# Performance work log

Measured on AMD Instinct MI355X. Metric: run time of the kernel, lower is better.

The kernel has to match this reference:

```python
import math
import numpy as np
import jax
import jax.numpy as jnp
from jax import lax

D_MODEL = 1024
BATCH = 16
SEQ = 256
DEPTH = 2
DEC_BATCH = 4
DEC_SEQ = 1024

GRID_W = 64
D_MIX = D_MODEL // 2
D_FF = ((8 * D_MODEL // 3) + 127) // 128 * 128
N_MOD = 9
SSD_P = 64
SSD_H = D_MIX // SSD_P
SSD_N = 64
SSD_G = 2
SSD_CONV = 3
SSD_CHUNK = 64
SSD_XBC = D_MIX + 2 * SSD_G * SSD_N
SSD_COLS = D_MIX + SSD_XBC + 2 * SSD_H
GLA_H = 4
GLA_DK = D_MIX // 2 // GLA_H
GLA_DV = D_MIX // GLA_H
GLA_LR = 16
GLA_GATE_NORM = 16.0
GLA_CHUNK = 64
GLA_COLS = 2 * GLA_H * GLA_DK + 2 * D_MIX + 2 * GLA_LR
RW_N = 64
RW_H = D_MIX // RW_N
RW_LW = 64
RW_LA = 64
RW_LG = 128
RW_COLS = 3 * D_MIX + 2 * RW_LW + RW_LA + RW_LG
GATE_COLS = 3 * D_MODEL
N_IN = SSD_COLS + GLA_COLS + RW_COLS + GATE_COLS
RMS_EPS = 1e-6
RW_GN_EPS = 64e-5


def _split(x, sizes):
    return jnp.split(x, np.cumsum(sizes)[:-1].tolist(), axis=-1)


def _rev(t):
    return jnp.flip(t, axis=1)


def rmsnorm(x, g):
    xf = x.astype(jnp.float32)
    y = xf * lax.rsqrt(jnp.mean(xf * xf, axis=-1, keepdims=True) + RMS_EPS)
    return (y * g.astype(jnp.float32)).astype(x.dtype)


def modulate(h, shift, scale):
    return h * (1 + scale) + shift


def swiglu(h, wg, wu, wd):
    return (jax.nn.silu(h @ wg) * (h @ wu)) @ wd


def grid_pos_embed(rows, cols, dim):
    quarter = dim // 4
    omega = 1.0 / (10000.0 ** (jnp.arange(quarter, dtype=jnp.float32) / quarter))
    er = jnp.arange(rows, dtype=jnp.float32)[:, None] * omega
    ec = jnp.arange(cols, dtype=jnp.float32)[:, None] * omega
    er = jnp.concatenate([jnp.sin(er), jnp.cos(er)], axis=-1)
    ec = jnp.concatenate([jnp.sin(ec), jnp.cos(ec)], axis=-1)
    emb = jnp.concatenate([jnp.broadcast_to(er[:, None], (rows, cols, dim // 2)),
                           jnp.broadcast_to(ec[None], (rows, cols, dim // 2))], axis=-1)
    return emb.reshape(rows * cols, dim)


def segsum(x):
    T = x.shape[-1]
    xr = jnp.broadcast_to(x[..., None], x.shape + (T,))
    xr = jnp.where(jnp.tril(jnp.ones((T, T), bool), -1), xr, 0.0)
    ss = jnp.cumsum(xr, axis=-2)
    return jnp.where(jnp.tril(jnp.ones((T, T), bool)), ss, -jnp.inf)


def centred_conv(x, w, b):
    K = w.shape[0]
    half = K // 2
    L = x.shape[1]
    xp = jnp.pad(x, ((0, 0), (half, half), (0, 0)))
    out = b + xp[:, 0:L] * w[0]
    for i in range(1, K):
        out = out + xp[:, i:i + L] * w[i]
    return out


def centred_shift_mix(p, mu):
    zero = jnp.zeros_like(p[:, :1])
    prev = jnp.concatenate([zero, p[:, :-1]], axis=1)
    nxt = jnp.concatenate([p[:, 1:], zero], axis=1)
    return p + (0.5 * (prev + nxt) - p) * mu


def ssd_chunked(X, Adt, Bm, Cm, S0):
    b, l, H, P = X.shape
    dt = X.dtype
    G = Bm.shape[2]
    J = H // G
    N = Bm.shape[3]
    nc = l // SSD_CHUNK
    Xc = X.reshape(b, nc, SSD_CHUNK, G, J, P)
    Bc = Bm.reshape(b, nc, SSD_CHUNK, G, N)
    Cc = Cm.reshape(b, nc, SSD_CHUNK, G, N)
    A = Adt.astype(jnp.float32).reshape(b, nc, SSD_CHUNK, G, J).transpose(0, 3, 4, 1, 2)
    A_cs = jnp.cumsum(A, axis=-1)
    Lmat = jnp.exp(segsum(A))
    Y_diag = jnp.einsum('bclgn,bcsgn,bgjcls,bcsgjp->bclgjp', Cc, Bc, Lmat, Xc)
    decay_states = jnp.exp(A_cs[..., -1:] - A_cs)
    states = jnp.einsum('bcsgn,bgjcs,bcsgjp->bcgjpn', Bc, decay_states, Xc)
    S0r = S0.reshape(b, G, J, P, N).astype(states.dtype)
    states = jnp.concatenate([S0r[:, None], states], axis=1)
    chunk_end = jnp.pad(A_cs[..., -1], ((0, 0), (0, 0), (0, 0), (1, 0)))
    decay_chunk = jnp.exp(segsum(chunk_end))
    new_states = jnp.einsum('bgjzc,bcgjpn->bzgjpn', decay_chunk, states)
    S_in, S_fin = new_states[:, :-1], new_states[:, -1]
    Y_off = jnp.einsum('bclgn,bcgjpn,bgjcl->bclgjp', Cc, S_in, jnp.exp(A_cs))
    Y = (Y_diag + Y_off).reshape(b, l, H, P)
    return Y.astype(dt), S_fin.reshape(b, H, P, N).astype(dt)


def gla_chunked(q, k, v, lg, S0):
    b, l, h, dk = q.shape
    dv = v.shape[-1]
    dt = q.dtype
    C = GLA_CHUNK
    nc = l // C
    f32 = jnp.float32
    qc = q.astype(f32).reshape(b, nc, C, h, dk)
    kc = k.astype(f32).reshape(b, nc, C, h, dk)
    vc = v.astype(f32).reshape(b, nc, C, h, dv)
    bc = jnp.cumsum(lg.astype(f32).reshape(b, nc, C, h, dk), axis=2)
    causal = jnp.tril(jnp.ones((C, C), bool))[None, None, :, :, None, None]
    diff = bc[:, :, :, None] - bc[:, :, None, :]
    decay = jnp.exp(jnp.where(causal, diff, -jnp.inf))
    A = jnp.einsum('bnthk,bnshk,bntshk->bnhts', qc, kc, decay)
    o_intra = jnp.einsum('bnhts,bnshv->bnthv', A, vc)
    last = bc[:, :, -1]
    q_dec = qc * jnp.exp(bc)
    k_dec = kc * jnp.exp(last[:, :, None] - bc)
    kv = jnp.einsum('bnshk,bnshv->bnhkv', k_dec, vc)

    def step(S, inp):
        dec, kv_n = inp
        return dec[..., None] * S + kv_n, S

    S_fin, S_in = lax.scan(step, S0.astype(f32), (jnp.moveaxis(jnp.exp(last), 1, 0), jnp.moveaxis(kv, 1, 0)))
    S_in = jnp.moveaxis(S_in, 0, 1)
    o_inter = jnp.einsum('bnthk,bnhkv->bnthv', q_dec, S_in)
    o = (o_intra + o_inter).reshape(b, l, h, dv)
    return o.astype(dt), S_fin.astype(dt)


def rwkv_scan(r, w, k, v, kk, a, S0, reverse):
    def step(S, inp):
        r_t, w_t, k_t, v_t, kk_t, a_t = inp
        Skk = jnp.einsum('bhvk,bhk->bhv', S, kk_t)
        S = S * w_t[:, :, None, :] - Skk[..., None] * (kk_t * a_t)[:, :, None, :] + v_t[..., None] * k_t[:, :, None, :]
        return S, jnp.einsum('bhvk,bhk->bhv', S, r_t)

    xs = tuple(jnp.moveaxis(t, 1, 0) for t in (r, w, k, v, kk, a))
    S_fin, o = lax.scan(step, S0.astype(jnp.float32), xs, reverse=reverse)
    return jnp.moveaxis(o, 0, 1), S_fin


def ssd_branch(p, st, lp):
    b, L, _ = p.shape
    z, xbc, dt_raw = _split(p, [D_MIX, SSD_XBC, 2 * SSD_H])
    xbc = jax.nn.silu(centred_conv(xbc, lp['ssd_conv_w'], lp['ssd_conv_b']))
    xs, bm, cm = _split(xbc, [D_MIX, SSD_G * SSD_N, SSD_G * SSD_N])
    xs = xs.reshape(b, L, SSD_H, SSD_P)
    bm = bm.reshape(b, L, SSD_G, SSD_N)
    cm = cm.reshape(b, L, SSD_G, SSD_N)
    dt = jax.nn.softplus((dt_raw.reshape(b, L, 2, SSD_H) + lp['ssd_dt_bias']).astype(jnp.float32))
    a = -jnp.exp(lp['ssd_A_log'].astype(jnp.float32))
    y = xs * (lp['ssd_D'][0] + lp['ssd_D'][1])[:, None]
    finals = []
    for d in range(2):
        xd = (xs * dt[:, :, d, :, None]).astype(xs.dtype)
        ad = dt[:, :, d] * a[d]
        if d == 0:
            yd, sd = ssd_chunked(xd, ad, bm, cm, st[:, 0])
        else:
            yd, sd = ssd_chunked(_rev(xd), _rev(ad), _rev(bm), _rev(cm), st[:, 1])
            yd = _rev(yd)
        y = y + yd
        finals.append(sd)
    y = rmsnorm(y.reshape(b, L, D_MIX) * jax.nn.silu(z), lp['ssd_norm'])
    return y @ lp['w_ssd_o'], jnp.stack(finals, axis=1)


def gla_branch(p, st, lp):
    b, L, _ = p.shape
    q, k, v, g, lr = _split(p, [GLA_H * GLA_DK, GLA_H * GLA_DK, D_MIX, D_MIX, 2 * GLA_LR])
    q = q.reshape(b, L, GLA_H, GLA_DK) * (GLA_DK ** -0.5)
    k = k.reshape(b, L, GLA_H, GLA_DK)
    v = v.reshape(b, L, GLA_H, GLA_DV)
    lr = lr.reshape(b, L, 2, GLA_LR)
    outs = []
    finals = []
    for d in range(2):
        lg = jax.nn.log_sigmoid((lr[:, :, d] @ lp['gla_gk_w'][d] + lp['gla_gk_b'][d]).astype(jnp.float32)) / GLA_GATE_NORM
        lg = lg.reshape(b, L, GLA_H, GLA_DK)
        if d == 0:
            od, sd = gla_chunked(q, k, v, lg, st[:, 0])
        else:
            od, sd = gla_chunked(_rev(q), _rev(k), _rev(v), _rev(lg), st[:, 1])
            od = _rev(od)
        outs.append(od)
        finals.append(sd)
    o = rmsnorm(outs[0] + outs[1], lp['gla_norm']).reshape(b, L, D_MIX) * jax.nn.silu(g)
    return o @ lp['w_gla_o'], jnp.stack(finals, axis=1)


def rwkv_branch(p, st, lp):
    b, L, _ = p.shape
    f32 = jnp.float32
    p = centred_shift_mix(p, lp['rw_mu'])
    r, k, v, wlr, alr, glr = _split(p, [D_MIX, D_MIX, D_MIX, 2 * RW_LW, RW_LA, RW_LG])
    a = jax.nn.sigmoid((lp['rw_a0'] + alr @ lp['rw_a2']).astype(f32))
    g = jax.nn.sigmoid(glr) @ lp['rw_g2']

    def hd(t):
        return t.reshape(b, L, RW_H, RW_N)

    r, k, v, a = hd(r.astype(f32)), hd(k.astype(f32)), hd(v.astype(f32)), hd(a)
# ... rest of the reference not shown
```

## Files before the change

kernel.hip:

```cpp
#include <hip/hip_runtime.h>
#include <hip/hip_cooperative_groups.h>
#include <cstdio>
namespace cg = cooperative_groups;
namespace pg8 {
#define PG8_LAS __attribute__((address_space(3)))
typedef unsigned short bf16_t;
typedef short bf16x8 __attribute__((ext_vector_type(8)));
typedef float f32x4 __attribute__((ext_vector_type(4)));
typedef unsigned u32x4 __attribute__((ext_vector_type(4)));
constexpr int BM = 256, BK = 64, HALF = 128, HTB = HALF * BK * 2  , STAGE_BYTES = 8 * HTB, NXCD = 8, WGM = 8;

__host__ __device__ __forceinline__ int lds_byte(int r, int c) { const int st = (r >> 4) * 2 + (c >> 5), rr = r & 15, cc = c & 31, ob = rr * 64 + cc * 2; return st * 1024 + (ob ^ (((ob >> 9) & 1) << 5)); }
__host__ __device__ __forceinline__ void stage_rc(int b, int& R, int& C) { const int st = b / 1024, sb = b % 1024, swz = sb ^ (((sb >> 9) & 1) << 5); R = (st >> 1) * 16 + swz / 64; C = (st & 1) * 32 + (swz % 64) / 2; }
__host__ __device__ __forceinline__ int perm32(int rho) { const int n = rho >> 4, i = rho & 15; return 8 * (i >> 2) + 4 * n + (i & 3); }

struct Unit { int pm, pn; };
struct Gemm { const bf16_t* A; const bf16_t* Bt; int M, N, K, ld, nreal; size_t asl, bsl; };

struct StaticOrder {
    int nM, nN, nwg, G, c;
    __host__ __device__ void init(int M, int N, int G_, int c_) { nM = M / BM; nN = N / BM; nwg = nM * nN; G = G_; c = c_; }
    __host__ __device__ bool next(int i, Unit& u) const {
        const long L = (long)i * G + c; if (L >= nwg) return false;
        int wgid = (int)L; { const int q = nwg / NXCD, r = nwg % NXCD, xcd = wgid % NXCD, off = wgid / NXCD; wgid = (xcd < r ? xcd * (q + 1) : r * (q + 1) + (xcd - r) * q) + off; }
// ... 302 lines not shown
    for (int i = c.bid * NT + c.tid; i < NSM * KSM; i += c.G * NT) {
        const int n = i / KSM, k = i % KSM; float v = 0.f;
        if (n < 512) { if (k < 64) v = w2[k * 512 + n]; }
        else if (n < 1024) { if (k >= 64 && k < 128) v = w2[64 * 512 + (k - 64) * 512 + (n - 512)]; }
        else if (n < 1536) { if (k >= 128 && k < 192) v = a2[(k - 128) * 512 + (n - 1024)]; }
        else if (n < 2048) { if (k >= 192 && k < 320) v = g2[(k - 192) * 512 + (n - 1536)]; }
        else if (n < 2304) { if (k >= 320 && k < 336) v = gk[(k - 320) * 256 + (n - 2048)]; }
        else { if (k >= 336 && k < 352) v = gk[16 * 256 + (k - 336) * 256 + (n - 2304)]; }
        c.WSM_()[i] = f2bf(v);
    }
}

__device__ void phase_init(const Ctx& c) {
    const float* xp = c.in[0]; const float* xs = c.in[1];
    for (int i = c.bid * NT + c.tid; i < T * D / 4; i += c.G * NT) {
        const int r = i >> 8, c4 = (i & 255) * 4;
        f32x4 v;
        if (r < 4096) v = *(const f32x4*)(xp + (size_t)r * D + c4);
        else {
            v = *(const f32x4*)(xs + (size_t)(r - 4096) * D + c4);
            const int t = (r - 4096) & 1023, gr = t >> 6, gc = t & 63;
#pragma unroll
            for (int j = 0; j < 4; ++j) { const int cc = c4 + j, seg = cc >> 8, ii = cc & 255;
                const float omega = __expf(-(float)ii * (9.210340371976184f / 256.0f)); const float ang = (float)(seg < 2 ? gr : gc) * omega;
                v[j] += (seg & 1) ? __cosf(ang) : __sinf(ang); }
        }
        *(f32x4*)(c.X_() + (size_t)r * D + c4) = v;
    }
    LAS float* sc = (LAS float*)c.lds;
    LAS float* red = sc + 5 * 1024;
    for (int i = c.tid; i < 5 * 1024; i += NT) { const int cd = i >> 10, k = i & 1023; const float x = cd == 0 ? c.in[6][k] : c.in[5][(cd - 1) * 1024 + k]; sc[i] = siluf_(x); }
    __syncthreads();
    for (int it = c.bid; it < 288; it += c.G) {
        const int l = it / 144, n0 = (it % 144) * 64, c4 = (c.tid & 15) * 4, kg = c.tid >> 4;
        const float* w = c.in[8] + (size_t)l * 1024 * 9216 + n0 + c4;
        f32x4 a0 = (f32x4){0.f, 0.f, 0.f, 0.f}, a1 = a0, a2 = a0, a3 = a0, a4 = a0;
#pragma unroll 8
        for (int k = kg * 32; k < kg * 32 + 32; ++k) { const f32x4 wv = *(const f32x4*)(w + (size_t)k * 9216); a0 += wv * sc[k]; a1 += wv * sc[1024 + k]; a2 += wv * sc[2048 + k]; a3 += wv * sc[3072 + k]; a4 += wv * sc[4096 + k]; }
        *(LAS f32x4*)(red + (kg * 5 + 0) * 64 + c4) = a0; *(LAS f32x4*)(red + (kg * 5 + 1) * 64 + c4) = a1; *(LAS f32x4*)(red + (kg * 5 + 2) * 64 + c4) = a2; *(LAS f32x4*)(red + (kg * 5 + 3) * 64 + c4) = a3; *(LAS f32x4*)(red + (kg * 5 + 4) * 64 + c4) = a4;
        __syncthreads();
        if (c.tid < 320) { const int cd = c.tid >> 6, cl = c.tid & 63; float s = c.in[9][l * 9216 + n0 + cl];
#pragma unroll
            for (int g = 0; g < 32; ++g) s += red[(g * 5 + cd) * 64 + cl];
            c.ADA_()[(l * 5 + cd) * 9216 + n0 + cl] = s; }
        __syncthreads();
    }
}

__device__ void phase_norm(const Ctx& c, int l, int which, bool addP) {
    const bf16_t* P = c.OUTS_();
    const float* g = c.in[7] + (l * 3 + which) * 1024;
    for (int r = c.gw; r < T; r += c.NW) {
        float* xr = c.X_() + (size_t)r * D; f32x4 v[4]; float ss = 0.f;
#pragma unroll
        for (int j = 0; j < 4; ++j) { v[j] = *(const f32x4*)(xr + (c.lane + 64 * j) * 4); if (addP) { const u32x2 pw = *(const u32x2*)(P + (size_t)r * D + (c.lane + 64 * j) * 4), pv = *(const u32x2*)(P + (size_t)T * D + (size_t)r * D + (c.lane + 64 * j) * 4); v[j] = v[j] + ((f32x4){bflo(pw.x), bfhi(pw.x), bflo(pw.y), bfhi(pw.y)} + (f32x4){bflo(pv.x), bfhi(pv.x), bflo(pv.y), bfhi(pv.y)}); *(f32x4*)(xr + (c.lane + 64 * j) * 4) = v[j]; } ss += v[j][0] * v[j][0] + v[j][1] * v[j][1] + v[j][2] * v[j][2] + v[j][3] * v[j][3]; }
        ss = wave_sum(ss, c.lane); const float rs = rsqrtf(ss * (1.0f / 1024.0f) + 1e-6f);
        const float* sh = c.ADA_() + (l * 5 + cond_of_row(r)) * 9216 + (which * 3) * 1024; const float* scl = sh + 1024;
#pragma unroll
        for (int j = 0; j < 4; ++j) { const int cc = (c.lane + 64 * j) * 4; const f32x4 gg = *(const f32x4*)(g + cc), s1 = *(const f32x4*)(scl + cc), s0 = *(const f32x4*)(sh + cc);
            const f32x4 o = v[j] * rs * gg * (s1 + 1.0f) + s0; u32x2 w; w.x = cvt_pk_bf16(o[0], o[1]); w.y = cvt_pk_bf16(o[2], o[3]); *(u32x2*)(c.H_() + (size_t)r * D + cc) = w; }
    }
}
__device__ void phase_final_norm(const Ctx& c) {
    const float* g = c.in[38]; const bf16_t* P = c.OUTS_();
    for (int r = c.gw; r < T; r += c.NW) {
        float* xr = c.X_() + (size_t)r * D; f32x4 v[4]; float ss = 0.f;
#pragma unroll
        for (int j = 0; j < 4; ++j) { const u32x2 pw = *(const u32x2*)(P + (size_t)r * D + (c.lane + 64 * j) * 4), pv = *(const u32x2*)(P + (size_t)T * D + (size_t)r * D + (c.lane + 64 * j) * 4); v[j] = *(const f32x4*)(xr + (c.lane + 64 * j) * 4) + ((f32x4){bflo(pw.x), bfhi(pw.x), bflo(pw.y), bfhi(pw.y)} + (f32x4){bflo(pv.x), bfhi(pv.x), bflo(pv.y), bfhi(pv.y)}); ss += v[j][0] * v[j][0] + v[j][1] * v[j][1] + v[j][2] * v[j][2] + v[j][3] * v[j][3]; }
        ss = wave_sum(ss, c.lane); const float rs = rsqrtf(ss * (1.0f / 1024.0f) + 1e-6f);
#pragma unroll
        for (int j = 0; j < 4; ++j) { const int cc = (c.lane + 64 * j) * 4; *(f32x4*)(xr + cc) = v[j] * rs * *(const f32x4*)(g + cc); }
    }
}

struct EpiGU { static constexpr bool PERM = true, AFTER_DRAIN = false; bf16_t* O;
    __device__ __forceinline__ void operator()(const f32x4 (&acc)[2][2][4][2], const pg8::Unit& u, int wr, int wc, int fr, int fq) const {
// ... 107 lines not shown
    const float* mu = c.in[25] + l * 1856; const float* rkk = c.in[31] + l * 512; const float* gkw = c.in[21] + l * 2 * 16 * 256; const float* gkb = c.in[22] + l * 512;
    const int lane = c.lane;
    for (int r = c.gw; r < T; r += c.NW) {
        int t, L; if (r < 4096) { t = r & 255; L = 256; } else { t = (r - 4096) & 1023; L = 1024; }
        const bool hp = t > 0, hn = t < L - 1;
        const bf16_t* p0 = c.PROJ_() + (size_t)r * NPROJ; const bf16_t* pm = hp ? p0 - NPROJ : p0; const bf16_t* pn = hn ? p0 + NPROJ : p0;
        const float fp = hp ? 1.f : 0.f, fn = hn ? 1.f : 0.f;
#pragma unroll
        for (int it = 0; it < 2; ++it) { const int g = lane + 64 * it; if (g < 96) { const int cc = g * 8; float x0[8], xm[8], xn[8], w0[8], w1[8], w2[8], bb[8], o[8];
            unpack8(*(const u32x4*)(p0 + 512 + cc), x0); unpack8(*(const u32x4*)(pm + 512 + cc), xm); unpack8(*(const u32x4*)(pn + 512 + cc), xn);
            ldf8(cw + cc, w0); ldf8(cw + 768 + cc, w1); ldf8(cw + 1536 + cc, w2); ldf8(cb + cc, bb);
#pragma unroll
            for (int j = 0; j < 8; ++j) o[j] = siluf_(bb[j] + w0[j] * xm[j] * fp + w1[j] * x0[j] + w2[j] * xn[j] * fn);
            *(u32x4*)(c.XBC_() + (size_t)r * 768 + cc) = pack8(o); } }
        if (lane < 16) c.DT_()[r * 16 + lane] = softplusf_(bf2f(p0[1280 + lane]) + dtb[lane]);
#pragma unroll
        for (int it = 0; it < 4; ++it) { const int g = lane + 64 * it; if (g < 232) { const int cc = g * 8; float x0[8], xm[8], xn[8], m8[8], o[8];
            unpack8(*(const u32x4*)(p0 + C_RW + cc), x0); unpack8(*(const u32x4*)(pm + C_RW + cc), xm); unpack8(*(const u32x4*)(pn + C_RW + cc), xn); ldf8(mu + cc, m8);
#pragma unroll
            for (int j = 0; j < 8; ++j) o[j] = x0[j] + (0.5f * (xm[j] * fp + xn[j] * fn) - x0[j]) * m8[j];
            if (it == 0) *(u32x4*)(c.RWR_() + (size_t)r * 512 + cc) = pack8(o);
            else if (it == 1) { const int ck = cc - 512; *(u32x4*)(c.RWK_() + (size_t)r * 512 + ck) = pack8(o); float kw[8], kq[8]; ldf8(rkk + ck, kw); float ss = 0.f;
#pragma unroll
                for (int j = 0; j < 8; ++j) { kq[j] = o[j] * kw[j]; ss += kq[j] * kq[j]; }
                ss = dred8(ss); const float inv = 1.0f / fmaxf(sqrtf(ss), 1e-12f);
#pragma unroll
                for (int j = 0; j < 8; ++j) kq[j] *= inv;
                *(u32x4*)(c.RWKK_() + (size_t)r * 512 + ck) = pack8(kq); }
            else if (it == 2) *(u32x4*)(c.RWV_() + (size_t)r * 512 + (cc - 1024)) = pack8(o);
            else { const int cl = cc - 1536;
#pragma unroll
                for (int j = 0; j < 8; ++j) { const float e2 = __expf(2.0f * o[j]); const float th = 1.0f - 2.0f / (1.0f + e2); const float sg = sigmoidf_(o[j]); o[j] = cl < 128 ? th : (cl < 192 ? o[j] : sg); }
                *(u32x4*)(c.LOWA_() + (size_t)r * KSM + cl) = pack8(o); } } }
        if (lane < 8) *(u32x4*)(c.LOWA_() + (size_t)r * KSM + 320 + lane * 8) = (u32x4){0u, 0u, 0u, 0u};
        {
            const int d = lane >> 5, cg = lane & 31; const float* gwp = gkw + d * 16 * 256 + cg * 8; float lr[16], acc[8];
            unpack8(*(const u32x4*)(p0 + C_GLA + 1536 + d * 16), lr); unpack8(*(const u32x4*)(p0 + C_GLA + 1536 + d * 16 + 8), lr + 8); ldf8(gkb + d * 256 + cg * 8, acc);
#pragma unroll
            for (int i = 0; i < 16; ++i) { float w[8]; ldf8(gwp + i * 256, w);
#pragma unroll
                for (int j = 0; j < 8; ++j) acc[j] += lr[i] * w[j]; }
#pragma unroll
            for (int j = 0; j < 8; ++j) acc[j] = 1.0f - __expf(softplusf_(-acc[j]) * (-1.0f / 16.0f));
            *(u32x4*)(c.SMALL_() + (size_t)r * NSM + 2048 + d * 256 + cg * 8) = pack8(acc); }
    }
}

struct SeqInfo { int L, row0, b, ctx; };
__device__ __forceinline__ SeqInfo seq_info(int s) { SeqInfo q; if (s < 16) { q.L = 256; q.row0 = s * 256; q.b = s; q.ctx = 1; } else { q.L = 1024; q.row0 = 4096 + (s - 16) * 1024; q.b = s - 16; q.ctx = 0; } return q; }

#ifndef PF_SSD
#define PF_SSD 8
#endif
#ifndef PF_GLA
#define PF_GLA 4
#endif
#ifndef PF_RW
#define PF_RW 2
#endif
__device__ __forceinline__ u32x4 ldu16(const bf16_t* ub, unsigned lo) { return *(const u32x4*)((const char*)ub + lo); }
__device__ __forceinline__ bf16_t ldu2(const bf16_t* ub, unsigned lo) { return *(const bf16_t*)((const char*)ub + lo); }
__device__ __forceinline__ float sel8(const float (&y)[8], int k) { float v = y[0]; v = k == 1 ? y[1] : v; v = k == 2 ? y[2] : v; v = k == 3 ? y[3] : v; v = k == 4 ? y[4] : v; v = k == 5 ? y[5] : v; v = k == 6 ? y[6] : v; v = k == 7 ? y[7] : v; return v; }

constexpr int REC = 336;
__device__ __forceinline__ void st8(LAS float* p, const u32x4 w) { float f[8]; unpack8(w, f); *(LAS f32x4*)p = (f32x4){f[0], f[1], f[2], f[3]}; *(LAS f32x4*)(p + 4) = (f32x4){f[4], f[5], f[6], f[7]}; }
__device__ __forceinline__ void ld8(const LAS float* p, float* f) { const f32x4 a = *(const LAS f32x4*)p, b = *(const LAS f32x4*)(p + 4); f[0] = a[0]; f[1] = a[1]; f[2] = a[2]; f[3] = a[3]; f[4] = b[0]; f[5] = b[1]; f[6] = b[2]; f[7] = b[3]; }

__device__ void scan_ssd(const Ctx& c, int l, int s, int dir, int hs) {
    const SeqInfo q = seq_info(s); const int h = hs >> 3, rg = hs & 7, lane = c.lane, r = lane >> 3, p = rg * 8 + r, np = lane & 7, g = h >> 2;
    float S[8];
    if (!q.ctx) { const float* st = c.in[2] + ((((size_t)q.b * 2 + l) * 2 + dir) * 8 + h) * 4096 + p * 64 + np * 8; const f32x4 a = *(const f32x4*)st, b = *(const f32x4*)(st + 4);
        S[0] = a[0]; S[1] = a[1]; S[2] = a[2]; S[3] = a[3]; S[4] = b[0]; S[5] = b[1]; S[6] = b[2]; S[7] = b[3]; }
    else {
#pragma unroll
        for (int j = 0; j < 8; ++j) S[j] = 0.f; }
    const float adh = -__expf(c.in[17][l * 16 + dir * 8 + h]) * 1.44269504f;
    const long sgn = dir ? -1 : 1; const size_t rbase = (size_t)q.row0 + (dir ? q.L - 1 : 0);
    LAS float* lb = (LAS float*)c.lds + c.wid * (8 * REC); LAS float* wr = lb + r * REC + np * 8; const LAS float* rd = lb + np * 8;
    const char* gX = (const char*)(c.XBC_() + (rbase + sgn * r) * 768); const float* gD = c.DT_() + (rbase + sgn * r) * 16 + dir * 8 + h; const long cX = sgn * 8 * 768 * 2, cD = sgn * 8 * 16;
    const unsigned loB = (512 + g * 64 + np * 8) * 2, loX = (h * 64 + rg * 8 + np) * 2;
    bf16_t* O = c.OUTS_() + (size_t)(0 * 2 + dir) * T * DMIX + (rbase + sgn * np) * DMIX + h * 64 + p;
    u32x4 nB, nC; bf16_t nx; float ndt;
#define SSD_LOAD() { nB = *(const u32x4*)(gX + loB); nC = *(const u32x4*)(gX + loB + 256); nx = *(const bf16_t*)(gX + loX); ndt = *gD; gX += cX; gD += cD; }
#define SSD_STORE() { st8(wr, nB); st8(wr + 64, nC); lb[r * REC + 320 + np] = bf2f(nx); lb[r * REC + 328] = ndt; }
    SSD_LOAD(); SSD_STORE();
    for (int i0 = 0; i0 < q.L; i0 += 8) {
        SSD_LOAD();
        float outv = 0.f;
#pragma unroll
        for (int j = 0; j < 8; ++j) {
            float B[8], C[8]; ld8(rd + j * REC, B); ld8(rd + j * REC + 64, C); const float x = lb[j * REC + 320 + r], dtv = lb[j * REC + 328];
            const float da = __builtin_amdgcn_exp2f(dtv * adh), xd = x * dtv; float y0 = 0.f, y1 = 0.f;
#pragma unroll
            for (int k = 0; k < 8; k += 2) { S[k] = da * S[k] + xd * B[k]; S[k + 1] = da * S[k + 1] + xd * B[k + 1]; y0 += S[k] * C[k]; y1 += S[k + 1] * C[k + 1]; }
            { const float yv = dred8(y0 + y1); outv = (np == j) ? yv : outv; }
        }
        *O = f2bf(outv); O += sgn * 8 * DMIX;
        SSD_STORE();
    }
    if (q.ctx) { float* o = c.out + OUT_SSD + ((((size_t)q.b * 2 + l) * 2 + dir) * 8 + h) * 4096 + p * 64 + np * 8; *(f32x4*)o = (f32x4){S[0], S[1], S[2], S[3]}; *(f32x4*)(o + 4) = (f32x4){S[4], S[5], S[6], S[7]}; }
}

__device__ void scan_gla(const Ctx& c, int l, int s, int dir, int hs) {
    const SeqInfo q = seq_info(s); const int h = hs >> 4, cg8 = hs & 15, lane = c.lane, r = lane >> 3, v = cg8 * 8 + r, kp = lane & 7;
    float S[8];
    if (!q.ctx) { const float* st = c.in[3] + (((((size_t)q.b * 2 + l) * 2 + dir) * 4 + h) * 64 + kp * 8) * 128 + v;
#pragma unroll
        for (int j = 0; j < 8; ++j) S[j] = st[j * 128]; }
    else {
#pragma unroll
        for (int j = 0; j < 8; ++j) S[j] = 0.f; }
    const long sgn = dir ? -1 : 1; const size_t rbase = (size_t)q.row0 + (dir ? q.L - 1 : 0);
    LAS float* lb = (LAS float*)c.lds + c.wid * (8 * REC); LAS float* wr = lb + r * REC + kp * 8; const LAS float* rd = lb + kp * 8;
    const char* gP = (const char*)(c.PROJ_() + (rbase + sgn * r) * NPROJ); const char* gS = (const char*)(c.SMALL_() + (rbase + sgn * r) * NSM); const long cP = sgn * 8 * NPROJ * 2, cS = sgn * 8 * NSM * 2;
    const unsigned loQ = (C_GLA + h * 64 + kp * 8) * 2, loV = (C_GLA + 512 + h * 128 + cg8 * 8 + kp) * 2, loG = (2048 + dir * 256 + h * 64 + kp * 8) * 2;
    bf16_t* O = c.OUTS_() + (size_t)(1 * 2 + dir) * T * DMIX + (rbase + sgn * kp) * DMIX + h * 128 + v;
    u32x4 nQ, nK, nG; bf16_t nv;
#define GLA_LOAD() { nQ = *(const u32x4*)(gP + loQ); nK = *(const u32x4*)(gP + loQ + 512); nG = *(const u32x4*)(gS + loG); nv = *(const bf16_t*)(gP + loV); gP += cP; gS += cS; }
#define GLA_STORE() { st8(wr, nQ); st8(wr + 64, nK); st8(wr + 128, nG); lb[r * REC + 320 + kp] = bf2f(nv); }
    GLA_LOAD(); GLA_STORE();
    for (int i0 = 0; i0 < q.L; i0 += 8) {
        GLA_LOAD();
        float outv = 0.f;
#pragma unroll
        for (int j = 0; j < 8; ++j) {
            float Q[8], K[8], G[8]; ld8(rd + j * REC, Q); ld8(rd + j * REC + 64, K); ld8(rd + j * REC + 128, G); const float vv = lb[j * REC + 320 + r]; float o0 = 0.f, o1 = 0.f;
#pragma unroll
            for (int k = 0; k < 8; k += 2) { S[k] = (S[k] - S[k] * G[k]) + K[k] * vv; S[k + 1] = (S[k + 1] - S[k + 1] * G[k + 1]) + K[k + 1] * vv; o0 += Q[k] * S[k]; o1 += Q[k + 1] * S[k + 1]; }
            { const float yv = dred8(o0 + o1); outv = (kp == j) ? yv : outv; }
        }
        *O = f2bf(outv * 0.125f); O += sgn * 8 * DMIX;
        GLA_STORE();
    }
    if (q.ctx) { float* o = c.out + OUT_GLA + (((((size_t)q.b * 2 + l) * 2 + dir) * 4 + h) * 64 + kp * 8) * 128 + v;
#pragma unroll
        for (int j = 0; j < 8; ++j) o[j * 128] = S[j]; }
}

__device__ void scan_rwkv(const Ctx& c, int l, int s, int dir, int hs) {
    const SeqInfo q = seq_info(s); const int h = hs >> 3, rg = hs & 7, lane = c.lane, r = lane >> 3, vr = rg * 8 + r, kp = lane & 7;
    float S[8];
    if (!q.ctx) { const float* st = c.in[4] + ((((size_t)q.b * 2 + l) * 2 + dir) * 8 + h) * 4096 + vr * 64 + kp * 8; const f32x4 a = *(const f32x4*)st, b = *(const f32x4*)(st + 4);
        S[0] = a[0]; S[1] = a[1]; S[2] = a[2]; S[3] = a[3]; S[4] = b[0]; S[5] = b[1]; S[6] = b[2]; S[7] = b[3]; }
    else {
#pragma unroll
        for (int j = 0; j < 8; ++j) S[j] = 0.f; }
    const long sgn = dir ? -1 : 1; const size_t rbase = (size_t)q.row0 + (dir ? q.L - 1 : 0);
    constexpr size_t AS2 = (size_t)T * DMIX * 2;
    LAS float* lb = (LAS float*)c.lds + c.wid * (8 * REC); LAS float* wr = lb + r * REC + kp * 8; const LAS float* rd = lb + kp * 8;
    const char* gR = (const char*)(c.RWR_() + (rbase + sgn * r) * 512 + h * 64 + kp * 8); const char* gS = (const char*)(c.SMALL_() + (rbase + sgn * r) * NSM + h * 64 + kp * 8);
    const char* gV = (const char*)(c.RWV_() + (rbase + sgn * r) * 512 + h * 64 + rg * 8 + kp); const long cR = sgn * 8 * 512 * 2, cS = sgn * 8 * NSM * 2;
    const unsigned loW = dir * 1024;
    bf16_t* O = c.OUTS_() + (size_t)(2 * 2 + dir) * T * DMIX + (rbase + sgn * kp) * DMIX + h * 64 + vr;
    u32x4 nR, nK, nKK, nA, nW; bf16_t nv;
#define RW_LOAD() { nR = *(const u32x4*)gR; nK = *(const u32x4*)(gR + AS2); nKK = *(const u32x4*)(gR + 3 * AS2); nA = *(const u32x4*)(gS + 2048); nW = *(const u32x4*)(gS + loW); nv = *(const bf16_t*)gV; gR += cR; gS += cS; gV += cR; }
#define RW_STORE() { st8(wr, nR); st8(wr + 64, nK); st8(wr + 128, nKK); st8(wr + 192, nA); st8(wr + 256, nW); lb[r * REC + 320 + kp] = bf2f(nv); }
    RW_LOAD(); RW_STORE();
    for (int i0 = 0; i0 < q.L; i0 += 8) {
        RW_LOAD();
        float outv = 0.f;
#pragma unroll
        for (int j = 0; j < 8; ++j) {
            float R[8], K[8], KK[8], A[8], W[8]; ld8(rd + j * REC, R); ld8(rd + j * REC + 64, K); ld8(rd + j * REC + 128, KK); ld8(rd + j * REC + 192, A); ld8(rd + j * REC + 256, W); const float vv = lb[j * REC + 320 + r];
            float s0 = 0.f, s1 = 0.f;
#pragma unroll
            for (int k = 0; k < 8; k += 2) { s0 += S[k] * KK[k]; s1 += S[k + 1] * KK[k + 1]; }
            const float skk = dred8(s0 + s1); float o0 = 0.f, o1 = 0.f;
#pragma unroll
            for (int k = 0; k < 8; k += 2) {
                S[k] = (S[k] - S[k] * W[k]) - skk * A[k] + vv * K[k]; S[k + 1] = (S[k + 1] - S[k + 1] * W[k + 1]) - skk * A[k + 1] + vv * K[k + 1];
                o0 += S[k] * R[k]; o1 += S[k + 1] * R[k + 1]; }
            { const float yv = dred8(o0 + o1); outv = (kp == j) ? yv : outv; }
        }
        *O = f2bf(outv); O += sgn * 8 * DMIX;
        RW_STORE();
    }
    if (q.ctx) { float* o = c.out + OUT_RWK + ((((size_t)q.b * 2 + l) * 2 + dir) * 8 + h) * 4096 + vr * 64 + kp * 8; *(f32x4*)o = (f32x4){S[0], S[1], S[2], S[3]}; *(f32x4*)(o + 4) = (f32x4){S[4], S[5], S[6], S[7]}; }
}

__device__ __forceinline__ void scan_item(const Ctx& c, int l, int bit) {
    int br, s, sub;
    if (bit < 192) { br = bit % 3; const int n = bit / 3; s = 16 + (n >> 4); sub = n & 15; }
    else { const int b2 = bit - 192; br = b2 % 3; const int n = b2 / 3; s = n >> 4; sub = n & 15; }
    const int dir = sub >> 3, hs = (sub & 7) * 8 + c.wid;
#ifdef ONLY_BR
    if (br == ONLY_BR) { if (ONLY_BR == 0) scan_ssd(c, l, s, dir, hs); else if (ONLY_BR == 1) scan_gla(c, l, s, dir, hs); else scan_rwkv(c, l, s, dir, hs); }
#else
    if (br == 0) scan_ssd(c, l, s, dir, hs); else if (br == 1) scan_gla(c, l, s, dir, hs); else scan_rwkv(c, l, s, dir, hs);
#endif
}
__device__ void phase_scan(const Ctx& c, int l) {
    if (c.G == 256) {
        const int ty = c.bid & 3, ix = c.bid >> 2; const int n = ty == 0 ? 2 : (ty == 3 ? 7 : 3);
        for (int k = 0; k < n; ++k) {
            int it;
            if (ty == 0) it = k == 0 ? ix * 3 + 2 : 192 + ix * 3 + 0;
            else if (ty == 1) it = k == 0 ? ix * 3 + 1 : (k == 1 ? 192 + ix * 3 + 2 : 192 + ix * 3 + 1);
            else if (ty == 2) it = k == 0 ? ix * 3 + 0 : 192 + (64 + 2 * ix + (k - 1)) * 3 + 2;
            else it = k == 0 ? 192 + (192 + ix) * 3 + 2 : (k < 4 ? 192 + (64 + 3 * ix + (k - 1)) * 3 + 1 : 192 + (64 + 3 * ix + (k - 4)) * 3 + 0);
            scan_item(c, l, it);
        }
    } else { for (int it = c.bid; it < 960; it += c.G) scan_item(c, l, it); }
}

__device__ void phase_postpass(const Ctx& c, int l) {
    const int lane = c.lane, c0 = lane * 8;
    const float* Dp = c.in[18] + l * 16; const float* snorm = c.in[19] + l * 512; const float* gnorm = c.in[23] + l * 128;
    const float* rk = c.in[33] + l * 512; const float* lnw = c.in[34] + l * 512; const float* lnb = c.in[35] + l * 512;
    constexpr size_t SL = (size_t)T * DMIX;
    for (int r0 = c.gw; r0 < T; r0 += 2 * c.NW) {
        u32x4 q[2][13];
#pragma unroll
        for (int e = 0; e < 2; ++e) { const int r = min(r0 + e * c.NW, T - 1); const bf16_t* p0 = c.PROJ_() + (size_t)r * NPROJ; const bf16_t* of = c.OUTS_() + (size_t)r * DMIX + c0;
            q[e][0] = *(const u32x4*)of; q[e][1] = *(const u32x4*)(of + SL); q[e][2] = *(const u32x4*)(c.XBC_() + (size_t)r * 768 + c0); q[e][3] = *(const u32x4*)(p0 + c0);
            q[e][4] = *(const u32x4*)(of + 2 * SL); q[e][5] = *(const u32x4*)(of + 3 * SL); q[e][6] = *(const u32x4*)(p0 + C_GLA + 1024 + c0);
            q[e][7] = *(const u32x4*)(of + 4 * SL); q[e][8] = *(const u32x4*)(of + 5 * SL); q[e][9] = *(const u32x4*)(c.RWR_() + (size_t)r * 512 + c0); q[e][10] = *(const u32x4*)(c.RWK_() + (size_t)r * 512 + c0);
            q[e][11] = *(const u32x4*)(c.RWV_() + (size_t)r * 512 + c0); q[e][12] = *(const u32x4*)(c.SMALL_() + (size_t)r * NSM + 1536 + c0); }
#pragma unroll
        for (int e = 0; e < 2; ++e) { const int r = r0 + e * c.NW; if (r >= T) break;
            bf16_t* of = c.OUTS_() + (size_t)r * DMIX + c0;
            {
                float a[8], b[8], x[8], z[8], y[8]; unpack8(q[e][0], a); unpack8(q[e][1], b); unpack8(q[e][2], x); unpack8(q[e][3], z);
                const int h = lane >> 3; const float dsum = Dp[h] + Dp[8 + h]; float ss = 0.f;
#pragma unroll
                for (int j = 0; j < 8; ++j) { y[j] = (x[j] * dsum + a[j] + b[j]) * siluf_(z[j]); ss += y[j] * y[j]; }
                ss = wave_sum(ss, c.lane); const float rs = rsqrtf(ss * (1.0f / 512.0f) + 1e-6f);
#pragma unroll
                for (int j = 0; j < 8; ++j) y[j] = y[j] * rs * snorm[c0 + j];
                *(u32x4*)of = pack8(y);
            }
            {
                float a[8], b[8], g[8], y[8]; unpack8(q[e][4], a); unpack8(q[e][5], b); unpack8(q[e][6], g);
                float ss = 0.f;
#pragma unroll
                for (int j = 0; j < 8; ++j) { y[j] = a[j] + b[j]; ss += y[j] * y[j]; }
                ss = dred8(ss); ss += shx(ss, c.lane, 8);
                const float rs = rsqrtf(ss * (1.0f / 128.0f) + 1e-6f);
#pragma unroll
                for (int j = 0; j < 8; ++j) y[j] = y[j] * rs * gnorm[(c0 + j) & 127] * siluf_(g[j]);
                *(u32x4*)(of + 2 * SL) = pack8(y);
            }
            {
                float a[8], b[8], rr[8], kk[8], vv[8], gg[8], y[8];
                unpack8(q[e][7], a); unpack8(q[e][8], b); unpack8(q[e][9], rr); unpack8(q[e][10], kk); unpack8(q[e][11], vv); unpack8(q[e][12], gg);
                float sm = 0.f, bon = 0.f;
#pragma unroll
                for (int j = 0; j < 8; ++j) { y[j] = a[j] + b[j]; sm += y[j]; bon += rr[j] * kk[j] * rk[c0 + j]; }
                sm = dred8(sm); bon = dred8(bon); const float mean = sm * (1.0f / 64.0f); float vs = 0.f;
#pragma unroll
                for (int j = 0; j < 8; ++j) { y[j] -= mean; vs += y[j] * y[j]; }
                vs = dred8(vs); const float rs = rsqrtf(vs * (1.0f / 64.0f) + 64e-5f);
#pragma unroll
// ... 95 lines not shown
```

Baseline: 2.301 ms.

## Rework scan work split, adaLN GEMV mapping, and postpass row batching

The SSD and GLA scans now give each wave two state rows (or value columns) per lane. That halves the number of scan items for these two branches and reuses the loaded B/C and Q/K/G values across both rows. The scan item numbering and the 256-block balanced schedule are rebuilt around the new item counts for RWKV, GLA and SSD. The adaLN conditioning GEMV switches from float4 columns with 32 k-groups to scalar columns with 8 k-groups, which shrinks the LDS reduction. Postpass row batching becomes a PPT macro that defaults to 1 instead of 2, and a few asm barriers are added to control register use. More register state per lane in the scans may lower occupancy, and the new schedule changes load balance.

```diff
diff --git a/kernel.hip b/kernel.hip
--- a/kernel.hip
+++ b/kernel.hip
@@ -358,16 +358,16 @@
     for (int i = c.tid; i < 5 * 1024; i += NT) { const int cd = i >> 10, k = i & 1023; const float x = cd == 0 ? c.in[6][k] : c.in[5][(cd - 1) * 1024 + k]; sc[i] = siluf_(x); }
     __syncthreads();
     for (int it = c.bid; it < 288; it += c.G) {
-        const int l = it / 144, n0 = (it % 144) * 64, c4 = (c.tid & 15) * 4, kg = c.tid >> 4;
-        const float* w = c.in[8] + (size_t)l * 1024 * 9216 + n0 + c4;
-        f32x4 a0 = (f32x4){0.f, 0.f, 0.f, 0.f}, a1 = a0, a2 = a0, a3 = a0, a4 = a0;
-#pragma unroll 8
-        for (int k = kg * 32; k < kg * 32 + 32; ++k) { const f32x4 wv = *(const f32x4*)(w + (size_t)k * 9216); a0 += wv * sc[k]; a1 += wv * sc[1024 + k]; a2 += wv * sc[2048 + k]; a3 += wv * sc[3072 + k]; a4 += wv * sc[4096 + k]; }
-        *(LAS f32x4*)(red + (kg * 5 + 0) * 64 + c4) = a0; *(LAS f32x4*)(red + (kg * 5 + 1) * 64 + c4) = a1; *(LAS f32x4*)(red + (kg * 5 + 2) * 64 + c4) = a2; *(LAS f32x4*)(red + (kg * 5 + 3) * 64 + c4) = a3; *(LAS f32x4*)(red + (kg * 5 + 4) * 64 + c4) = a4;
+        const int l = it / 144, n0 = (it % 144) * 64, col = c.tid & 63, kg = c.tid >> 6;
+        const float* w = c.in[8] + (size_t)l * 1024 * 9216 + n0 + col;
+        float a0 = 0.f, a1 = 0.f, a2 = 0.f, a3 = 0.f, a4 = 0.f;
+#pragma unroll 16
+        for (int k = kg * 128; k < kg * 128 + 128; ++k) { const float wv = w[(size_t)k * 9216]; a0 += sc[k] * wv; a1 += sc[1024 + k] * wv; a2 += sc[2048 + k] * wv; a3 += sc[3072 + k] * wv; a4 += sc[4096 + k] * wv; }
+        red[(kg * 5 + 0) * 64 + col] = a0; red[(kg * 5 + 1) * 64 + col] = a1; red[(kg * 5 + 2) * 64 + col] = a2; red[(kg * 5 + 3) * 64 + col] = a3; red[(kg * 5 + 4) * 64 + col] = a4;
         __syncthreads();
         if (c.tid < 320) { const int cd = c.tid >> 6, cl = c.tid & 63; float s = c.in[9][l * 9216 + n0 + cl];
 #pragma unroll
-            for (int g = 0; g < 32; ++g) s += red[(g * 5 + cd) * 64 + cl];
+            for (int g = 0; g < 8; ++g) s += red[(g * 5 + cd) * 64 + cl];
             c.ADA_()[(l * 5 + cd) * 9216 + n0 + cl] = s; }
         __syncthreads();
     }
@@ -541,7 +541,7 @@
 #pragma unroll
                 for (int j = 0; j < 8; ++j) { const float e2 = __expf(2.0f * o[j]); const float th = 1.0f - 2.0f / (1.0f + e2); const float sg = sigmoidf_(o[j]); o[j] = cl < 128 ? th : (cl < 192 ? o[j] : sg); }
                 *(u32x4*)(c.LOWA_() + (size_t)r * KSM + cl) = pack8(o); } } }
-        if (lane < 8) *(u32x4*)(c.LOWA_() + (size_t)r * KSM + 320 + lane * 8) = (u32x4){0u, 0u, 0u, 0u};
+        if (lane < 8) { unsigned z = 0u; asm volatile("" : "+v"(z)); *(u32x4*)(c.LOWA_() + (size_t)r * KSM + 320 + lane * 8) = (u32x4){z, z, z, z}; }
         {
             const int d = lane >> 5, cg = lane & 31; const float* gwp = gkw + d * 16 * 256 + cg * 8; float lr[16], acc[8];
             unpack8(*(const u32x4*)(p0 + C_GLA + 1536 + d * 16), lr); unpack8(*(const u32x4*)(p0 + C_GLA + 1536 + d * 16 + 8), lr + 8); ldf8(gkb + d * 256 + cg * 8, acc);
@@ -575,75 +575,88 @@
 __device__ __forceinline__ void st8(LAS float* p, const u32x4 w) { float f[8]; unpack8(w, f); *(LAS f32x4*)p = (f32x4){f[0], f[1], f[2], f[3]}; *(LAS f32x4*)(p + 4) = (f32x4){f[4], f[5], f[6], f[7]}; }
 __device__ __forceinline__ void ld8(const LAS float* p, float* f) { const f32x4 a = *(const LAS f32x4*)p, b = *(const LAS f32x4*)(p + 4); f[0] = a[0]; f[1] = a[1]; f[2] = a[2]; f[3] = a[3]; f[4] = b[0]; f[5] = b[1]; f[6] = b[2]; f[7] = b[3]; }
 
-__device__ void scan_ssd(const Ctx& c, int l, int s, int dir, int hs) {
-    const SeqInfo q = seq_info(s); const int h = hs >> 3, rg = hs & 7, lane = c.lane, r = lane >> 3, p = rg * 8 + r, np = lane & 7, g = h >> 2;
-    float S[8];
-    if (!q.ctx) { const float* st = c.in[2] + ((((size_t)q.b * 2 + l) * 2 + dir) * 8 + h) * 4096 + p * 64 + np * 8; const f32x4 a = *(const f32x4*)st, b = *(const f32x4*)(st + 4);
-        S[0] = a[0]; S[1] = a[1]; S[2] = a[2]; S[3] = a[3]; S[4] = b[0]; S[5] = b[1]; S[6] = b[2]; S[7] = b[3]; }
-    else {
-#pragma unroll
-        for (int j = 0; j < 8; ++j) S[j] = 0.f; }
+__device__ void scan_ssd(const Ctx& c, int l, int s, int dir, int hp) {
+    const SeqInfo q = seq_info(s); const int h = hp * 2 + (c.wid >> 2), w4 = c.wid & 3, lane = c.lane, r = lane >> 3, p0 = w4 * 16 + r, np = lane & 7, g = h >> 2;
+    float S[2][8];
+#pragma unroll
+    for (int e = 0; e < 2; ++e) {
+        if (!q.ctx) { const float* st = c.in[2] + ((((size_t)q.b * 2 + l) * 2 + dir) * 8 + h) * 4096 + (p0 + 8 * e) * 64 + np * 8; const f32x4 a = *(const f32x4*)st, b = *(const f32x4*)(st + 4);
+            S[e][0] = a[0]; S[e][1] = a[1]; S[e][2] = a[2]; S[e][3] = a[3]; S[e][4] = b[0]; S[e][5] = b[1]; S[e][6] = b[2]; S[e][7] = b[3]; }
+        else {
+#pragma unroll
+            for (int j = 0; j < 8; ++j) S[e][j] = 0.f; } }
     const float adh = -__expf(c.in[17][l * 16 + dir * 8 + h]) * 1.44269504f;
     const long sgn = dir ? -1 : 1; const size_t rbase = (size_t)q.row0 + (dir ? q.L - 1 : 0);
     LAS float* lb = (LAS float*)c.lds + c.wid * (8 * REC); LAS float* wr = lb + r * REC + np * 8; const LAS float* rd = lb + np * 8;
     const char* gX = (const char*)(c.XBC_() + (rbase + sgn * r) * 768); const float* gD = c.DT_() + (rbase + sgn * r) * 16 + dir * 8 + h; const long cX = sgn * 8 * 768 * 2, cD = sgn * 8 * 16;
-    const unsigned loB = (512 + g * 64 + np * 8) * 2, loX = (h * 64 + rg * 8 + np) * 2;
-    bf16_t* O = c.OUTS_() + (size_t)(0 * 2 + dir) * T * DMIX + (rbase + sgn * np) * DMIX + h * 64 + p;
-    u32x4 nB, nC; bf16_t nx; float ndt;
-#define SSD_LOAD() { nB = *(const u32x4*)(gX + loB); nC = *(const u32x4*)(gX + loB + 256); nx = *(const bf16_t*)(gX + loX); ndt = *gD; gX += cX; gD += cD; }
-#define SSD_STORE() { st8(wr, nB); st8(wr + 64, nC); lb[r * REC + 320 + np] = bf2f(nx); lb[r * REC + 328] = ndt; }
+    const unsigned loB = (512 + g * 64 + np * 8) * 2, loX = (h * 64 + w4 * 16 + np) * 2;
+    bf16_t* O = c.OUTS_() + (size_t)(0 * 2 + dir) * T * DMIX + (rbase + sgn * np) * DMIX + h * 64 + p0;
+    u32x4 nB, nC; bf16_t nx0, nx1; float ndt;
+#define SSD_LOAD() { nB = *(const u32x4*)(gX + loB); nC = *(const u32x4*)(gX + loB + 256); nx0 = *(const bf16_t*)(gX + loX); nx1 = *(const bf16_t*)(gX + loX + 16); ndt = *gD; gX += cX; gD += cD; }
+#define SSD_STORE() { st8(wr, nB); st8(wr + 64, nC); lb[r * REC + 128 + np] = bf2f(nx0); lb[r * REC + 136 + np] = bf2f(nx1); lb[r * REC + 144] = ndt; }
     SSD_LOAD(); SSD_STORE();
     for (int i0 = 0; i0 < q.L; i0 += 8) {
         SSD_LOAD();
-        float outv = 0.f;
+        float out0 = 0.f, out1 = 0.f;
 #pragma unroll
         for (int j = 0; j < 8; ++j) {
-            float B[8], C[8]; ld8(rd + j * REC, B); ld8(rd + j * REC + 64, C); const float x = lb[j * REC + 320 + r], dtv = lb[j * REC + 328];
-            const float da = __builtin_amdgcn_exp2f(dtv * adh), xd = x * dtv; float y0 = 0.f, y1 = 0.f;
-#pragma unroll
-            for (int k = 0; k < 8; k += 2) { S[k] = da * S[k] + xd * B[k]; S[k + 1] = da * S[k + 1] + xd * B[k + 1]; y0 += S[k] * C[k]; y1 += S[k + 1] * C[k + 1]; }
-            { const float yv = dred8(y0 + y1); outv = (np == j) ? yv : outv; }
+            float B[8], C[8]; ld8(rd + j * REC, B); ld8(rd + j * REC + 64, C); const float x0 = lb[j * REC + 128 + r], x1 = lb[j * REC + 136 + r], dtv = lb[j * REC + 144];
+            const float da = __builtin_amdgcn_exp2f(dtv * adh), xd0 = x0 * dtv, xd1 = x1 * dtv; float ya = 0.f, yb = 0.f, za = 0.f, zb = 0.f;
+#pragma unroll
+            for (int k = 0; k < 8; k += 2) {
+                S[0][k] = da * S[0][k] + xd0 * B[k]; S[0][k + 1] = da * S[0][k + 1] + xd0 * B[k + 1]; ya += S[0][k] * C[k]; yb += S[0][k + 1] * C[k + 1];
+                S[1][k] = da * S[1][k] + xd1 * B[k]; S[1][k + 1] = da * S[1][k + 1] + xd1 * B[k + 1]; za += S[1][k] * C[k]; zb += S[1][k + 1] * C[k + 1]; }
+            { const float yv = dred8(ya + yb), zv = dred8(za + zb); out0 = (np == j) ? yv : out0; out1 = (np == j) ? zv : out1; }
         }
-        *O = f2bf(outv); O += sgn * 8 * DMIX;
+        O[0] = f2bf(out0); O[8] = f2bf(out1); O += sgn * 8 * DMIX;
         SSD_STORE();
     }
-    if (q.ctx) { float* o = c.out + OUT_SSD + ((((size_t)q.b * 2 + l) * 2 + dir) * 8 + h) * 4096 + p * 64 + np * 8; *(f32x4*)o = (f32x4){S[0], S[1], S[2], S[3]}; *(f32x4*)(o + 4) = (f32x4){S[4], S[5], S[6], S[7]}; }
-}
-
-__device__ void scan_gla(const Ctx& c, int l, int s, int dir, int hs) {
-    const SeqInfo q = seq_info(s); const int h = hs >> 4, cg8 = hs & 15, lane = c.lane, r = lane >> 3, v = cg8 * 8 + r, kp = lane & 7;
-    float S[8];
-    if (!q.ctx) { const float* st = c.in[3] + (((((size_t)q.b * 2 + l) * 2 + dir) * 4 + h) * 64 + kp * 8) * 128 + v;
-#pragma unroll
-        for (int j = 0; j < 8; ++j) S[j] = st[j * 128]; }
-    else {
-#pragma unroll
-        for (int j = 0; j < 8; ++j) S[j] = 0.f; }
+    if (q.ctx) {
+#pragma unroll
+        for (int e = 0; e < 2; ++e) { int ln = lane; asm volatile("" : "+v"(ln)); float* o = c.out + OUT_SSD + ((((size_t)q.b * 2 + l) * 2 + dir) * 8 + h) * 4096 + (w4 * 16 + (ln >> 3) + 8 * e) * 64 + (ln & 7) * 8; *(f32x4*)o = (f32x4){S[e][0], S[e][1], S[e][2], S[e][3]}; *(f32x4*)(o + 4) = (f32x4){S[e][4], S[e][5], S[e][6], S[e][7]}; } }
+}
+
+__device__ void scan_gla(const Ctx& c, int l, int s, int dir, int h) {
+    const SeqInfo q = seq_info(s); const int lane = c.lane, r = lane >> 3, v0 = c.wid * 16 + r, kp = lane & 7;
+    float S[2][8];
+#pragma unroll
+    for (int e = 0; e < 2; ++e) {
+        if (!q.ctx) { const float* st = c.in[3] + (((((size_t)q.b * 2 + l) * 2 + dir) * 4 + h) * 64 + kp * 8) * 128 + v0 + 8 * e;
+#pragma unroll
+            for (int j = 0; j < 8; ++j) S[e][j] = st[j * 128]; }
+        else {
+#pragma unroll
+            for (int j = 0; j < 8; ++j) S[e][j] = 0.f; } }
     const long sgn = dir ? -1 : 1; const size_t rbase = (size_t)q.row0 + (dir ? q.L - 1 : 0);
     LAS float* lb = (LAS float*)c.lds + c.wid * (8 * REC); LAS float* wr = lb + r * REC + kp * 8; const LAS float* rd = lb + kp * 8;
     const char* gP = (const char*)(c.PROJ_() + (rbase + sgn * r) * NPROJ); const char* gS = (const char*)(c.SMALL_() + (rbase + sgn * r) * NSM); const long cP = sgn * 8 * NPROJ * 2, cS = sgn * 8 * NSM * 2;
-    const unsigned loQ = (C_GLA + h * 64 + kp * 8) * 2, loV = (C_GLA + 512 + h * 128 + cg8 * 8 + kp) * 2, loG = (2048 + dir * 256 + h * 64 + kp * 8) * 2;
-    bf16_t* O = c.OUTS_() + (size_t)(1 * 2 + dir) * T * DMIX + (rbase + sgn * kp) * DMIX + h * 128 + v;
-    u32x4 nQ, nK, nG; bf16_t nv;
-#define GLA_LOAD() { nQ = *(const u32x4*)(gP + loQ); nK = *(const u32x4*)(gP + loQ + 512); nG = *(const u32x4*)(gS + loG); nv = *(const bf16_t*)(gP + loV); gP += cP; gS += cS; }
-#define GLA_STORE() { st8(wr, nQ); st8(wr + 64, nK); st8(wr + 128, nG); lb[r * REC + 320 + kp] = bf2f(nv); }
+    const unsigned loQ = (C_GLA + h * 64 + kp * 8) * 2, loV = (C_GLA + 512 + h * 128 + c.wid * 16 + kp) * 2, loG = (2048 + dir * 256 + h * 64 + kp * 8) * 2;
+    bf16_t* O = c.OUTS_() + (size_t)(1 * 2 + dir) * T * DMIX + (rbase + sgn * kp) * DMIX + h * 128 + v0;
+    u32x4 nQ, nK, nG; bf16_t nv0, nv1;
+#define GLA_LOAD() { nQ = *(const u32x4*)(gP + loQ); nK = *(const u32x4*)(gP + loQ + 512); nG = *(const u32x4*)(gS + loG); nv0 = *(const bf16_t*)(gP + loV); nv1 = *(const bf16_t*)(gP + loV + 16); gP += cP; gS += cS; }
+#define GLA_STORE() { st8(wr, nQ); st8(wr + 64, nK); st8(wr + 128, nG); lb[r * REC + 192 + kp] = bf2f(nv0); lb[r * REC + 200 + kp] = bf2f(nv1); }
     GLA_LOAD(); GLA_STORE();
     for (int i0 = 0; i0 < q.L; i0 += 8) {
         GLA_LOAD();
-        float outv = 0.f;
-#pragma unroll
+        float out0 = 0.f, out1 = 0.f;
+#pragma unroll 4
         for (int j = 0; j < 8; ++j) {
-            float Q[8], K[8], G[8]; ld8(rd + j * REC, Q); ld8(rd + j * REC + 64, K); ld8(rd + j * REC + 128, G); const float vv = lb[j * REC + 320 + r]; float o0 = 0.f, o1 = 0.f;
-#pragma unroll
-            for (int k = 0; k < 8; k += 2) { S[k] = (S[k] - S[k] * G[k]) + K[k] * vv; S[k + 1] = (S[k + 1] - S[k + 1] * G[k + 1]) + K[k + 1] * vv; o0 += Q[k] * S[k]; o1 += Q[k + 1] * S[k + 1]; }
-            { const float yv = dred8(o0 + o1); outv = (kp == j) ? yv : outv; }
+            float Q[8], K[8], G[8]; ld8(rd + j * REC, Q); ld8(rd + j * REC + 64, K); ld8(rd + j * REC + 128, G); const float va = lb[j * REC + 192 + r], vb = lb[j * REC + 200 + r];
+            float oa = 0.f, ob = 0.f, pa = 0.f, pb = 0.f;
+#pragma unroll
+            for (int k = 0; k < 8; k += 2) {
+                S[0][k] = (S[0][k] - S[0][k] * G[k]) + K[k] * va; S[0][k + 1] = (S[0][k + 1] - S[0][k + 1] * G[k + 1]) + K[k + 1] * va; oa += Q[k] * S[0][k]; ob += Q[k + 1] * S[0][k + 1];
+                S[1][k] = (S[1][k] - S[1][k] * G[k]) + K[k] * vb; S[1][k + 1] = (S[1][k + 1] - S[1][k + 1] * G[k + 1]) + K[k + 1] * vb; pa += Q[k] * S[1][k]; pb += Q[k + 1] * S[1][k + 1]; }
+            { const float yv = dred8(oa + ob), zv = dred8(pa + pb); out0 = (kp == j) ? yv : out0; out1 = (kp == j) ? zv : out1; }
         }
-        *O = f2bf(outv * 0.125f); O += sgn * 8 * DMIX;
+        O[0] = f2bf(out0 * 0.125f); O[8] = f2bf(out1 * 0.125f); O += sgn * 8 * DMIX;
         GLA_STORE();
     }
-    if (q.ctx) { float* o = c.out + OUT_GLA + (((((size_t)q.b * 2 + l) * 2 + dir) * 4 + h) * 64 + kp * 8) * 128 + v;
-#pragma unroll
-        for (int j = 0; j < 8; ++j) o[j * 128] = S[j]; }
+    if (q.ctx) {
+#pragma unroll
+        for (int e = 0; e < 2; ++e) { int ln = lane; asm volatile("" : "+v"(ln)); float* o = c.out + OUT_GLA + (((((size_t)q.b * 2 + l) * 2 + dir) * 4 + h) * 64 + (ln & 7) * 8) * 128 + c.wid * 16 + (ln >> 3) + 8 * e;
+#pragma unroll
+            for (int j = 0; j < 8; ++j) o[j * 128] = S[e][j]; } }
 }
 
 __device__ void scan_rwkv(const Ctx& c, int l, int s, int dir, int hs) {
@@ -687,46 +700,46 @@
     if (q.ctx) { float* o = c.out + OUT_RWK + ((((size_t)q.b * 2 + l) * 2 + dir) * 8 + h) * 4096 + vr * 64 + kp * 8; *(f32x4*)o = (f32x4){S[0], S[1], S[2], S[3]}; *(f32x4*)(o + 4) = (f32x4){S[4], S[5], S[6], S[7]}; }
 }
 
-__device__ __forceinline__ void scan_item(const Ctx& c, int l, int bit) {
-    int br, s, sub;
-    if (bit < 192) { br = bit % 3; const int n = bit / 3; s = 16 + (n >> 4); sub = n & 15; }
-    else { const int b2 = bit - 192; br = b2 % 3; const int n = b2 / 3; s = n >> 4; sub = n & 15; }
-    const int dir = sub >> 3, hs = (sub & 7) * 8 + c.wid;
-#ifdef ONLY_BR
-    if (br == ONLY_BR) { if (ONLY_BR == 0) scan_ssd(c, l, s, dir, hs); else if (ONLY_BR == 1) scan_gla(c, l, s, dir, hs); else scan_rwkv(c, l, s, dir, hs); }
-#else
-    if (br == 0) scan_ssd(c, l, s, dir, hs); else if (br == 1) scan_gla(c, l, s, dir, hs); else scan_rwkv(c, l, s, dir, hs);
-#endif
-}
+__device__ __forceinline__ void scan_item(const Ctx& c, int l, int id) {
+    if (id < 320) { int n = id, s; if (n < 64) s = 16 + (n >> 4); else { n -= 64; s = n >> 4; }
+        const int sub = n & 15; scan_rwkv(c, l, s, sub >> 3, (sub & 7) * 8 + c.wid); }
+    else { const bool gla = id < 480; int m = gla ? id - 320 : id - 480, s; if (m < 32) s = 16 + (m >> 3); else { m -= 32; s = m >> 3; }
+        const int sub = m & 7; if (gla) scan_gla(c, l, s, sub >> 2, sub & 3); else scan_ssd(c, l, s, sub >> 2, sub & 3); }
+}
+#define RW_L(n) (n)
+#define RW_S(n) (64 + (n))
+#define GLA_L(m) (320 + (m))
+#define GLA_S(m) (320 + 32 + (m))
+#define SSD_L(m) (480 + (m))
+#define SSD_S(m) (480 + 32 + (m))
 __device__ void phase_scan(const Ctx& c, int l) {
-    if (c.G == 256) {
-        const int ty = c.bid & 3, ix = c.bid >> 2; const int n = ty == 0 ? 2 : (ty == 3 ? 7 : 3);
-        for (int k = 0; k < n; ++k) {
-            int it;
-            if (ty == 0) it = k == 0 ? ix * 3 + 2 : 192 + ix * 3 + 0;
-            else if (ty == 1) it = k == 0 ? ix * 3 + 1 : (k == 1 ? 192 + ix * 3 + 2 : 192 + ix * 3 + 1);
-            else if (ty == 2) it = k == 0 ? ix * 3 + 0 : 192 + (64 + 2 * ix + (k - 1)) * 3 + 2;
-            else it = k == 0 ? 192 + (192 + ix) * 3 + 2 : (k < 4 ? 192 + (64 + 3 * ix + (k - 1)) * 3 + 1 : 192 + (64 + 3 * ix + (k - 4)) * 3 + 0);
-            scan_item(c, l, it);
-        }
-    } else { for (int it = c.bid; it < 960; it += c.G) scan_item(c, l, it); }
-}
-
+    const bool bal = c.G == 256; const int n = bal ? ((c.bid & 7) < 4 ? 1 : 4) : (640 - c.bid + c.G - 1) / c.G;
+    for (int k = 0; k < n; ++k) {
+        int bl = c.bid; asm volatile("" : "+s"(bl));
+        const int cl = bl & 7, ix = bl >> 3, j = (cl - 4) * 32 + ix;
+        const int id = !bal ? bl + k * c.G : (cl < 2 ? RW_L(ix * 2 + cl) : (cl == 2 ? GLA_L(ix) : (cl == 3 ? SSD_L(ix) : (k == 0 ? RW_S(2 * j) : (k == 1 ? RW_S(2 * j + 1) : (k == 2 ? GLA_S(j) : SSD_S(j)))))));
+        scan_item(c, l, id);
+    }
+}
+
+#ifndef PPT
+#define PPT 1
+#endif
 __device__ void phase_postpass(const Ctx& c, int l) {
     const int lane = c.lane, c0 = lane * 8;
     const float* Dp = c.in[18] + l * 16; const float* snorm = c.in[19] + l * 512; const float* gnorm = c.in[23] + l * 128;
     const float* rk = c.in[33] + l * 512; const float* lnw = c.in[34] + l * 512; const float* lnb = c.in[35] + l * 512;
     constexpr size_t SL = (size_t)T * DMIX;
-    for (int r0 = c.gw; r0 < T; r0 += 2 * c.NW) {
-        u32x4 q[2][13];
-#pragma unroll
-        for (int e = 0; e < 2; ++e) { const int r = min(r0 + e * c.NW, T - 1); const bf16_t* p0 = c.PROJ_() + (size_t)r * NPROJ; const bf16_t* of = c.OUTS_() + (size_t)r * DMIX + c0;
+    for (int r0 = c.gw; r0 < T; r0 += PPT * c.NW) {
+        u32x4 q[PPT][13];
+#pragma unroll
+        for (int e = 0; e < PPT; ++e) { const int r = min(r0 + e * c.NW, T - 1); const bf16_t* p0 = c.PROJ_() + (size_t)r * NPROJ; const bf16_t* of = c.OUTS_() + (size_t)r * DMIX + c0;
             q[e][0] = *(const u32x4*)of; q[e][1] = *(const u32x4*)(of + SL); q[e][2] = *(const u32x4*)(c.XBC_() + (size_t)r * 768 + c0); q[e][3] = *(const u32x4*)(p0 + c0);
             q[e][4] = *(const u32x4*)(of + 2 * SL); q[e][5] = *(const u32x4*)(of + 3 * SL); q[e][6] = *(const u32x4*)(p0 + C_GLA + 1024 + c0);
             q[e][7] = *(const u32x4*)(of + 4 * SL); q[e][8] = *(const u32x4*)(of + 5 * SL); q[e][9] = *(const u32x4*)(c.RWR_() + (size_t)r * 512 + c0); q[e][10] = *(const u32x4*)(c.RWK_() + (size_t)r * 512 + c0);
             q[e][11] = *(const u32x4*)(c.RWV_() + (size_t)r * 512 + c0); q[e][12] = *(const u32x4*)(c.SMALL_() + (size_t)r * NSM + 1536 + c0); }
 #pragma unroll
-        for (int e = 0; e < 2; ++e) { const int r = r0 + e * c.NW; if (r >= T) break;
+        for (int e = 0; e < PPT; ++e) { const int r = r0 + e * c.NW; if (r >= T) break;
             bf16_t* of = c.OUTS_() + (size_t)r * DMIX + c0;
             {
                 float a[8], b[8], x[8], z[8], y[8]; unpack8(q[e][0], a); unpack8(q[e][1], b); unpack8(q[e][2], x); unpack8(q[e][3], z);
```

Result: faster. 2.221 ms (-3.5%).
